# Kernel optimization log

Measured on AMD Instinct MI355X. Metric: run time of the kernel, lower is better.

## Reference

```python
"""Hybrid decoder trunk: 4 layers of a macaron block whose token-mixing sub-layer runs
parallel head groups (Hymba-style): differential attention heads (Diff-Transformer) and
multi-scale causal pooling channel groups (PoolFormer-style), sharing one combined input
projection and one output projection.

Input  x: (BATCH, SEQ, D_MODEL) float32
Output   : (BATCH, SEQ, D_MODEL) float32
"""
import math
import jax, jax.numpy as jnp
from jax import lax

D_MODEL = 1024
BATCH = 1
SEQ = 16384
DEPTH = 4

MIX_WIDTH = D_MODEL
ATTN_WIDTH = MIX_WIDTH // 2
POOL_WIDTH = MIX_WIDTH - ATTN_WIDTH
DIFF_HEAD_DIM = 64
N_DIFF_HEADS = ATTN_WIDTH // (2 * DIFF_HEAD_DIM)
N_POOL_GROUPS = 4
POOL_GROUP_WIDTH = POOL_WIDTH // N_POOL_GROUPS
POOL_WINDOWS = (2, 4, 8, 16)
D_FF = ((8 * D_MODEL // 3 + 255) // 256) * 256
IN_WIDTH = 3 * ATTN_WIDTH + POOL_WIDTH
ROPE_THETA = 10000.0
Q_BLOCK = 128
NORM_EPS = 1e-6


def rms_norm(x, g):
    xf = x.astype(jnp.float32)
    y = xf * lax.rsqrt(jnp.mean(xf * xf, axis=-1, keepdims=True) + NORM_EPS)
    return (y * g.astype(jnp.float32)).astype(x.dtype)


def swiglu(h, w_gate, w_up, w_down):
    return (jax.nn.silu(h @ w_gate) * (h @ w_up)) @ w_down


def rope_tables(seq, dim):
    inv_freq = ROPE_THETA ** (-jnp.arange(0, dim, 2, dtype=jnp.float32) / dim)
    ang = jnp.arange(seq, dtype=jnp.float32)[:, None] * inv_freq[None, :]
    ang = jnp.concatenate([ang, ang], axis=-1)
    return jnp.cos(ang), jnp.sin(ang)


def apply_rope(t, cos, sin):
    half = t.shape[-1] // 2
    t1, t2 = t[..., :half], t[..., half:]
    rot = jnp.concatenate([-t2, t1], axis=-1)
    c = cos[None, :, None, None, :]
    s = sin[None, :, None, None, :]
    return (t.astype(jnp.float32) * c + rot.astype(jnp.float32) * s).astype(t.dtype)


def diff_attention(q, k, v, lam):
    """Causal differential attention swept over 128-query blocks.
    q, k: (B, S, H, 2, d) (maps 1 and 2), v: (B, S, H, 2d), lam: scalar.
    Returns (B, S, H, 2d) = (softmax(Q1K1^T) - lam * softmax(Q2K2^T)) V."""
    B, S, H, _, d = q.shape
    nb = S // Q_BLOCK
    scale = d ** -0.5
    kt = jnp.transpose(k, (0, 2, 3, 1, 4))
    vt = jnp.transpose(v, (0, 2, 1, 3))
    qb = (q * scale).reshape(B, nb, Q_BLOCK, H, 2, d).transpose(1, 0, 3, 4, 2, 5)
    key_pos = jnp.arange(S, dtype=jnp.int32)
    starts = jnp.arange(nb, dtype=jnp.int32) * Q_BLOCK

    def block(args):
        q_blk, start = args
        s = jnp.einsum('bhcqd,bhckd->bhcqk', q_blk, kt).astype(jnp.float32)
        q_pos = start + jnp.arange(Q_BLOCK, dtype=jnp.int32)
        mask = key_pos[None, :] <= q_pos[:, None]
        s = jnp.where(mask, s, -jnp.inf)
        p = jax.nn.softmax(s, axis=-1)
        a = p[:, :, 0] - lam * p[:, :, 1]
        return jnp.einsum('bhqk,bhke->bhqe', a.astype(v.dtype), vt)

    out = lax.map(block, (qb, starts))
    return out.transpose(1, 0, 3, 2, 4).reshape(B, S, H, 2 * d)


def pool_mixer(u, w, scale):
    """Multi-scale causal pooling: group g averages over a trailing window POOL_WINDOWS[g]
    (cumulative-sum form, count excludes positions before 0), minus the token itself,
    then a per-group linear map and a per-channel scale. u: (B, S, POOL_WIDTH)."""
    B, S, _ = u.shape
    ug = u.reshape(B, S, N_POOL_GROUPS, POOL_GROUP_WIDTH).astype(jnp.float32)
    cs = jnp.cumsum(ug, axis=1)
    cs = jnp.concatenate([jnp.zeros_like(cs[:, :1]), cs], axis=1)
    pos = jnp.arange(S, dtype=jnp.int32)[:, None]
    win = jnp.array(POOL_WINDOWS, dtype=jnp.int32)[None, :]
    lo = jnp.maximum(pos + 1 - win, 0)
    grp = jnp.arange(N_POOL_GROUPS, dtype=jnp.int32)[None, :]
    window_sum = cs[:, 1:] - cs[:, lo, grp]
    count = jnp.minimum(pos + 1, win).astype(jnp.float32)
    diff = (window_sum / count[None, :, :, None] - ug).astype(u.dtype)
    y = jnp.einsum('bsgc,gce->bsge', diff, w).reshape(B, S, POOL_WIDTH)
    return y * scale


def setup_inputs(seed: int = 0) -> dict:
    key = jax.random.key(seed)
    ks = jax.random.split(key, 24)
    f32 = jnp.float32

    def normal(k, shape, s):
        return jax.random.normal(k, shape, dtype=f32) * s

    def gain(k, shape):
        return 1.0 + normal(k, shape, 0.02)

    return {
        "x": normal(ks[0], (BATCH, SEQ, D_MODEL), 1.0),
        "ffn1_norm": gain(ks[1], (DEPTH, D_MODEL)),
        "ffn1_w_gate": normal(ks[2], (DEPTH, D_MODEL, D_FF), D_MODEL ** -0.5),
        "ffn1_w_up": normal(ks[3], (DEPTH, D_MODEL, D_FF), D_MODEL ** -0.5),
        "ffn1_w_down": normal(ks[4], (DEPTH, D_FF, D_MODEL), D_FF ** -0.5),
        "mix_norm": gain(ks[5], (DEPTH, D_MODEL)),
        "w_in": normal(ks[6], (DEPTH, D_MODEL, IN_WIDTH), D_MODEL ** -0.5),
        "lambda_q1": normal(ks[7], (DEPTH, DIFF_HEAD_DIM), 0.1),
        "lambda_k1": normal(ks[8], (DEPTH, DIFF_HEAD_DIM), 0.1),
        "lambda_q2": normal(ks[9], (DEPTH, DIFF_HEAD_DIM), 0.1),
        "lambda_k2": normal(ks[10], (DEPTH, DIFF_HEAD_DIM), 0.1),
        "subln_gain": gain(ks[11], (DEPTH, 2 * DIFF_HEAD_DIM)),
        "pool_w": normal(ks[12], (DEPTH, N_POOL_GROUPS, POOL_GROUP_WIDTH, POOL_GROUP_WIDTH), POOL_GROUP_WIDTH ** -0.5),
        "pool_scale": gain(ks[13], (DEPTH, POOL_WIDTH)),
        "w_out": normal(ks[14], (DEPTH, MIX_WIDTH, D_MODEL), MIX_WIDTH ** -0.5),
        "ffn2_norm": gain(ks[15], (DEPTH, D_MODEL)),
        "ffn2_w_gate": normal(ks[16], (DEPTH, D_MODEL, D_FF), D_MODEL ** -0.5),
        "ffn2_w_up": normal(ks[17], (DEPTH, D_MODEL, D_FF), D_MODEL ** -0.5),
        "ffn2_w_down": normal(ks[18], (DEPTH, D_FF, D_MODEL), D_FF ** -0.5),
        "final_norm": gain(ks[19], (D_MODEL,)),
    }


def reference(x, ffn1_norm, ffn1_w_gate, ffn1_w_up, ffn1_w_down, mix_norm, w_in,
              lambda_q1, lambda_k1, lambda_q2, lambda_k2, subln_gain, pool_w, pool_scale,
              w_out, ffn2_norm, ffn2_w_gate, ffn2_w_up, ffn2_w_down, final_norm):
    B, S, _ = x.shape
    H, d = N_DIFF_HEADS, DIFF_HEAD_DIM
    cos, sin = rope_tables(S, d)

    for l in range(DEPTH):
        h = rms_norm(x, ffn1_norm[l])
        x = x + 0.5 * swiglu(h, ffn1_w_gate[l], ffn1_w_up[l], ffn1_w_down[l])

        h = rms_norm(x, mix_norm[l])
        proj = h @ w_in[l]
        q = proj[..., :ATTN_WIDTH].reshape(B, S, H, 2, d)
        k = proj[..., ATTN_WIDTH:2 * ATTN_WIDTH].reshape(B, S, H, 2, d)
        v = proj[..., 2 * ATTN_WIDTH:3 * ATTN_WIDTH].reshape(B, S, H, 2 * d)
        u = proj[..., 3 * ATTN_WIDTH:]

        q = apply_rope(q, cos, sin)
        k = apply_rope(k, cos, sin)
        lam_init = 0.8 - 0.6 * math.exp(-0.3 * l)
        lam = (jnp.exp(jnp.sum(lambda_q1[l].astype(jnp.float32) * lambda_k1[l].astype(jnp.float32)))
               - jnp.exp(jnp.sum(lambda_q2[l].astype(jnp.float32) * lambda_k2[l].astype(jnp.float32)))
               + lam_init)
        o = diff_attention(q, k, v, lam)
        o = rms_norm(o, subln_gain[l]) * (1.0 - lam_init)
        o = o.reshape(B, S, ATTN_WIDTH)

        p = pool_mixer(u, pool_w[l], pool_scale[l])

        x = x + jnp.concatenate([o, p], axis=-1) @ w_out[l]

        h = rms_norm(x, ffn2_norm[l])
        x = x + 0.5 * swiglu(h, ffn2_w_gate[l], ffn2_w_up[l], ffn2_w_down[l])

    return rms_norm(x, final_norm)
```

## Files before the change

### kernel.hip

```cpp
#include <hip/hip_runtime.h>
#include <hip/hip_cooperative_groups.h>
#include <cstdio>
#include <cstdint>
namespace cg = cooperative_groups;
namespace pg8 {
#define PG8_LAS __attribute__((address_space(3)))
typedef unsigned short bf16_t;
typedef short bf16x8 __attribute__((ext_vector_type(8)));
typedef float f32x4 __attribute__((ext_vector_type(4)));
typedef unsigned u32x4 __attribute__((ext_vector_type(4)));
constexpr int BM = 256, BK = 64, HALF = 128, HTB = HALF * BK * 2  , STAGE_BYTES = 8 * HTB, NXCD = 8, WGM = 8;

__host__ __device__ __forceinline__ int lds_byte(int r, int c) { const int st = (r >> 4) * 2 + (c >> 5), rr = r & 15, cc = c & 31, ob = rr * 64 + cc * 2; return st * 1024 + (ob ^ (((ob >> 9) & 1) << 5)); }
__host__ __device__ __forceinline__ void stage_rc(int b, int& R, int& C) { const int st = b / 1024, sb = b % 1024, swz = sb ^ (((sb >> 9) & 1) << 5); R = (st >> 1) * 16 + swz / 64; C = (st & 1) * 32 + (swz % 64) / 2; }
__host__ __device__ __forceinline__ int perm32(int rho) { const int n = rho >> 4, i = rho & 15; return 8 * (i >> 2) + 4 * n + (i & 3); }

struct Unit { int pm, pn; };
struct Gemm { const bf16_t* A; const bf16_t* Bt; int M, N, K; };

struct StaticOrder {
    int nM, nN, nwg, G, c;
    __host__ __device__ void init(int M, int N, int G_, int c_) { nM = M / BM; nN = N / BM; nwg = nM * nN; G = G_; c = c_; }
    __host__ __device__ bool next(int i, Unit& u) const {
        const long L = (long)i * G + c; if (L >= nwg) return false;
// ... 14 lines not shown
    const f32x2 s = (v * v) * (-0.72134752044f);
    f32x2 e; e.x = __builtin_amdgcn_exp2f(s.x); e.y = __builtin_amdgcn_exp2f(s.y);
    const f32x2 m = v * (q * e), r = v - m;
    f32x2 o; o.x = v.x < 0.f ? m.x : r.x; o.y = v.y < 0.f ? m.y : r.y; return o;
}

template <int ACT  > struct EpiBf16 {
    static constexpr bool PERM = true, AFTER_DRAIN = false; static_assert(ACT == 0 || ACT == 1, "EpiBf16: ACT is 0 (none) or 1 (gelu_pk)");
    bf16_t* O; int ldc; const float* bias; int split_cols; size_t split_stride; float scale0;
    __device__ __forceinline__ void operator()(const f32x4 (&acc)[2][2][4][2], const Unit& u, int wr, int wc, int fr, int fq) const {
        const int row0 = u.pm * BM + wr * 64 + fr; int colt = u.pn * BM; bf16_t* base = O;
        float sc = 1.f; if (split_cols) { const int t = colt / split_cols; base += (size_t)t * split_stride; colt -= t * split_cols; if (t == 0) sc = scale0; }
        const int col0 = colt + wc * 32 + 8 * fq, bcol0 = u.pn * BM + wc * 32 + 8 * fq;
        f32x4 bv[2][2];
#pragma unroll
        for (int bj = 0; bj < 2; ++bj)
#pragma unroll
            for (int n = 0; n < 2; ++n) bv[bj][n] = bias ? *(const f32x4*)(bias + bcol0 + bj * HALF + 4 * n) : (f32x4){0.f, 0.f, 0.f, 0.f};
#pragma unroll
        for (int ai = 0; ai < 2; ++ai)
#pragma unroll
            for (int m = 0; m < 4; ++m) { bf16_t* rowp = base + (size_t)(row0 + ai * HALF + m * 16) * ldc + col0;
#pragma unroll
                for (int bj = 0; bj < 2; ++bj) { f32x4 v0 = acc[ai][bj][m][0] + bv[bj][0], v1 = acc[ai][bj][m][1] + bv[bj][1];
                    if (ACT == 1) { f32x2 a = gelu_pk((f32x2){v0[0], v0[1]}), b = gelu_pk((f32x2){v0[2], v0[3]}), c = gelu_pk((f32x2){v1[0], v1[1]}), d = gelu_pk((f32x2){v1[2], v1[3]});
                        v0 = (f32x4){a.x, a.y, b.x, b.y}; v1 = (f32x4){c.x, c.y, d.x, d.y}; }
                    v0 = v0 * sc; v1 = v1 * sc; u32x4 w; w.x = cvt_pk_bf16(v0[0], v0[1]); w.y = cvt_pk_bf16(v0[2], v0[3]); w.z = cvt_pk_bf16(v1[0], v1[1]); w.w = cvt_pk_bf16(v1[2], v1[3]);
                    *(u32x4*)(rowp + bj * HALF) = w; } }
    }
};
__device__ __forceinline__ float rs_from_ss(const float* p) { const f32x4 a = ((const f32x4*)p)[0], b = ((const f32x4*)p)[1], c = ((const f32x4*)p)[2], d = ((const f32x4*)p)[3];
    const float ss = (((a[0] + a[1]) + (a[2] + a[3])) + ((b[0] + b[1]) + (b[2] + b[3]))) + (((c[0] + c[1]) + (c[2] + c[3])) + ((d[0] + d[1]) + (d[2] + d[3])));
    return __builtin_amdgcn_rsqf(ss * (1.0f / 1024.0f) + 1e-6f); }
#define EPI_ROW_SCALES(rs_, rowss_, row0_) do { f32x4 q_[8]; \
    _Pragma("unroll") for (int i_ = 0; i_ < 8; ++i_) q_[i_] = *(const f32x4*)((rowss_) + (size_t)((row0_) + (i_ >> 2) * HALF + (i_ & 3) * 16) * 16 + fq * 4); \
    _Pragma("unroll") for (int i_ = 0; i_ < 8; ++i_) { float s_ = (q_[i_][0] + q_[i_][1]) + (q_[i_][2] + q_[i_][3]); s_ += __shfl_xor(s_, 16); s_ += __shfl_xor(s_, 32); \
        rs_[i_] = __builtin_amdgcn_rsqf(s_ * (1.0f / 1024.0f) + 1e-6f); } } while (0)
struct EpiGateUp {
    static constexpr bool PERM = true, AFTER_DRAIN = false;
    bf16_t* H; const float* rowss;
    __device__ __forceinline__ void operator()(const f32x4 (&acc)[2][2][4][2], const Unit& u, int wr, int wc, int fr, int fq) const {
        const int row0 = u.pm * BM + wr * 64 + fr; const int col0 = u.pn * HALF + wc * 32 + 8 * fq;
        float rs[8]; EPI_ROW_SCALES(rs, rowss, row0);
#pragma unroll
        for (int ai = 0; ai < 2; ++ai)
#pragma unroll
            for (int m = 0; m < 4; ++m) { const int row = row0 + ai * HALF + m * 16; const float r = rs[ai * 4 + m];
                float hv[8];
#pragma unroll
                for (int n = 0; n < 2; ++n)
#pragma unroll
                    for (int e = 0; e < 4; ++e) { const float g = acc[ai][0][m][n][e] * r, up = acc[ai][1][m][n][e] * r;
                        const float sg = g * __builtin_amdgcn_rcpf(1.0f + __builtin_amdgcn_exp2f(g * -1.4426950408889634f)); hv[n * 4 + e] = sg * up; }
                u32x4 w; w.x = cvt_pk_bf16(hv[0], hv[1]); w.y = cvt_pk_bf16(hv[2], hv[3]); w.z = cvt_pk_bf16(hv[4], hv[5]); w.w = cvt_pk_bf16(hv[6], hv[7]);
                *(u32x4*)(H + (size_t)row * 2816 + col0) = w; }
    }
};
struct EpiResid {
    static constexpr bool PERM = true, AFTER_DRAIN = false;
    typedef __attribute__((address_space(1))) float gf32; typedef __attribute__((address_space(1))) f32x4 gf32x4;
    const gf32* xin; gf32* xout; bf16_t* xb; float* rowss_next; float alpha;
    __device__ __forceinline__ void operator()(const f32x4 (&acc)[2][2][4][2], const Unit& u, int wr, int wc, int fr, int fq) const {
        const int row0 = u.pm * BM + wr * 64 + fr; const int col0 = u.pn * BM + wc * 32 + 8 * fq;
        f32x4 b0[8], b1[8];
#define EPR_LD(B, dst) do { _Pragma("unroll") for (int mm = 0; mm < 2; ++mm) _Pragma("unroll") for (int bj = 0; bj < 2; ++bj) { \
            const size_t off = (size_t)(row0 + ((B) >> 1) * HALF + (((B) & 1) * 2 + mm) * 16) * 1024 + col0 + bj * HALF; \
            dst[mm * 4 + bj * 2] = *(const gf32x4*)(xin + off); dst[mm * 4 + bj * 2 + 1] = *(const gf32x4*)(xin + off + 4); } } while (0)
#define EPR_ST(B, src) do { _Pragma("unroll") for (int mm = 0; mm < 2; ++mm) { const int ai = (B) >> 1, m = ((B) & 1) * 2 + mm; const int row = row0 + ai * HALF + m * 16; float ss = 0.f; \
            _Pragma("unroll") for (int bj = 0; bj < 2; ++bj) { const size_t off = (size_t)row * 1024 + col0 + bj * HALF; \
                const f32x4 v0 = src[mm * 4 + bj * 2] + acc[ai][bj][m][0] * alpha, v1 = src[mm * 4 + bj * 2 + 1] + acc[ai][bj][m][1] * alpha; \
                *(gf32x4*)(xout + off) = v0; *(gf32x4*)(xout + off + 4) = v1; \
                ss += (v0[0] * v0[0] + v0[1] * v0[1]) + (v0[2] * v0[2] + v0[3] * v0[3]) + (v1[0] * v1[0] + v1[1] * v1[1]) + (v1[2] * v1[2] + v1[3] * v1[3]); \
                u32x4 w; w.x = cvt_pk_bf16(v0[0], v0[1]); w.y = cvt_pk_bf16(v0[2], v0[3]); w.z = cvt_pk_bf16(v1[0], v1[1]); w.w = cvt_pk_bf16(v1[2], v1[3]); \
                *(u32x4*)(xb + off) = w; } \
            ss += __shfl_xor(ss, 16); ss += __shfl_xor(ss, 32); \
            if (fq == 0) rowss_next[(size_t)row * 16 + u.pn * 4 + wc] = ss; } } while (0)
        EPR_LD(0, b0); EPR_LD(1, b1); __builtin_amdgcn_sched_barrier(0);
        EPR_ST(0, b0); __builtin_amdgcn_sched_barrier(0); EPR_LD(2, b0); __builtin_amdgcn_sched_barrier(0);
        EPR_ST(1, b1); __builtin_amdgcn_sched_barrier(0); EPR_LD(3, b1); __builtin_amdgcn_sched_barrier(0);
        EPR_ST(2, b0); __builtin_amdgcn_sched_barrier(0);
        EPR_ST(3, b1);
#undef EPR_LD
#undef EPR_ST
    }
};
struct EpiQKVU {
    static constexpr bool PERM = true, AFTER_DRAIN = false;
    bf16_t* O; const float* rowss; const float* rope;
    __device__ __forceinline__ void operator()(const f32x4 (&acc)[2][2][4][2], const Unit& u, int wr, int wc, int fr, int fq) const {
        const int row0 = u.pm * BM + wr * 64 + fr; const int col0 = u.pn * BM + wc * 32 + 8 * fq; const int sec = u.pn >> 1;
        const int j0 = 16 * (wc & 1) + 4 * fq;
        float rs[8]; EPI_ROW_SCALES(rs, rowss, row0);
#pragma unroll
        for (int ai = 0; ai < 2; ++ai) {
            f32x4 cs[4][2];
#pragma unroll
            for (int m = 0; m < 4; ++m) { cs[m][0] = (f32x4){1.f, 0.f, 1.f, 0.f}; cs[m][1] = cs[m][0];
                if (sec < 2) { const f32x4* rp = (const f32x4*)(rope + ((size_t)(row0 + ai * HALF + m * 16) * 32 + j0) * 2); cs[m][0] = rp[0]; cs[m][1] = rp[1]; } }
#pragma unroll
            for (int m = 0; m < 4; ++m) { const int row = row0 + ai * HALF + m * 16; float r = rs[ai * 4 + m]; if (sec == 0) r *= 0.125f * 1.4426950408889634f;
                const f32x4 cs0 = cs[m][0], cs1 = cs[m][1];
#pragma unroll
                for (int bj = 0; bj < 2; ++bj) { const f32x4 v0 = acc[ai][bj][m][0] * r, v1 = acc[ai][bj][m][1] * r;
                    const float o0 = v0[0] * cs0[0] - v0[1] * cs0[1], o1 = v0[1] * cs0[0] + v0[0] * cs0[1];
                    const float o2 = v0[2] * cs0[2] - v0[3] * cs0[3], o3 = v0[3] * cs0[2] + v0[2] * cs0[3];
                    const float o4 = v1[0] * cs1[0] - v1[1] * cs1[1], o5 = v1[1] * cs1[0] + v1[0] * cs1[1];
                    const float o6 = v1[2] * cs1[2] - v1[3] * cs1[3], o7 = v1[3] * cs1[2] + v1[2] * cs1[3];
                    u32x4 w; w.x = cvt_pk_bf16(o0, o1); w.y = cvt_pk_bf16(o2, o3); w.z = cvt_pk_bf16(o4, o5); w.w = cvt_pk_bf16(o6, o7);
                    *(u32x4*)(O + (size_t)row * 2112 + col0 + bj * HALF) = w; } } }
    }
};

template <class Epi, class Sched, bool ALIGN_EPI = false, bool SP2 = false>
__device__ __forceinline__ void gemm_phase(PG8_LAS unsigned char* lds, const Gemm g, const Sched& S, const Epi& E) {
    int tid_ = threadIdx.x; asm volatile("" : "+v"(tid_));
    const int tid = tid_, wid = __builtin_amdgcn_readfirstlane(tid >> 6), lane = tid & 63, wr = wid >> 2, wc = wid & 3, fr = lane & 15, fq = lane >> 4;
// ... 308 lines not shown
  #undef PKW
  #undef MX3
}
constexpr int ATTN_LDS_BYTES=LDS_BYTES;
struct AttnTensors { const bf16* Q; const bf16* K; const bf16* V; bf16* O; };
struct AttnUnit { int hc; int qb; };
struct StaticOrder {
  int vcu, G, bx;
  __device__ __forceinline__ StaticOrder(int grid,int block):vcu((grid%8==0)?(block%8)*(grid/8)+block/8:block),G(grid),bx(block){}
  __device__ __forceinline__ bool next(int i,AttnUnit&u)const{
    if(G==256){ if(i>=2)return false; const int s=vcu&31; u.hc=vcu>>5; u.qb=(i==0)?63-s:s; return true; }
    const int idx=i*G+bx; if(idx>=8*NQB)return false; u.hc=idx&7; u.qb=NQB-1-(idx>>3); return true; }
};
template<class Sched,int THRL=8> __device__ __forceinline__ void attn_phase(char*lds,const AttnTensors&T,const Sched&S){
  AttnUnit u;
  for(int i=0;S.next(i,u);++i){ const int h=u.hc>>1,c=u.hc&1;
    attn_unit<THRL>(u.qb,T.Q+h*128+c*64,T.K+h*128+c*64,T.V+h*128,T.O+u.hc*128,lds); }
}
#undef SBAR
#undef WAIT_BAR
}
constexpr int NWAVES = 8;
constexpr int M = 16384, D = 1024, FF = 2816, NGU = 2 * FF, NIN = 2048, DEPTH = 4;
constexpr size_t MiB = 1u << 20;
constexpr size_t WS_ROWSS = 1 * MiB;
constexpr size_t WS_ROPE = 2 * MiB;
constexpr size_t WS_XB = 8 * MiB;
constexpr size_t WS_H = 40 * MiB;
constexpr size_t WS_QKVU = 40 * MiB;
constexpr size_t WS_OBUF = 108 * MiB;
constexpr size_t WS_CAT = 140 * MiB;
constexpr size_t WS_W = 172 * MiB;
constexpr size_t OFF_GU1 = 0, OFF_DN1 = 11 * MiB, OFF_IN = 16 * MiB + 512 * 1024, OFF_OUT = 20 * MiB + 512 * 1024, OFF_GU2 = 22 * MiB + 512 * 1024, OFF_DN2 = 33 * MiB + 512 * 1024, W_LAYER = 39 * MiB;
constexpr size_t WS_END = WS_W + DEPTH * W_LAYER;
static_assert(attn_body::ATTN_LDS_BYTES <= 147392 && (size_t)NGU * D * 2 == 11 * MiB && (size_t)D * FF * 2 == 5 * MiB + 512 * 1024 && WS_H + (size_t)M * FF * 2 <= WS_CAT && WS_ROWSS + 16 * (size_t)M * 4 <= WS_ROPE && WS_ROPE + (size_t)M * 64 * 4 <= WS_XB, "ws map");
constexpr int LDS_BYTES = 147456;

#define LAS __attribute__((address_space(3)))
typedef unsigned short bf16;
typedef unsigned v4u __attribute__((ext_vector_type(4)));
typedef unsigned v2u __attribute__((ext_vector_type(2)));
typedef float f32x4 __attribute__((ext_vector_type(4)));
#define LDS_WAIT() asm volatile("s_waitcnt lgkmcnt(0)" ::: "memory")
__device__ __forceinline__ unsigned f2bf(float f) { unsigned u = __builtin_bit_cast(unsigned, f); return (u + 0x7fffu + ((u >> 16) & 1u)) >> 16; }
__device__ __forceinline__ unsigned pk2(float lo, float hi) { return f2bf(lo) | (f2bf(hi) << 16); }
__device__ __forceinline__ float bflo(unsigned w) { return __builtin_bit_cast(float, w << 16); }
__device__ __forceinline__ float bfhi(unsigned w) { return __builtin_bit_cast(float, w & 0xffff0000u); }
__device__ __forceinline__ float wave_sum(float v) {
#pragma unroll
    for (int o = 1; o < 64; o <<= 1) v += __shfl_xor(v, o);
    return v;
}
struct TrDesc { const float* W; const float* gk; bf16* WT; int N, k0, n0, Kd, rbase, rstride; };
__device__ __forceinline__ void tr_load(const TrDesc& d, int lane, f32x4 (&v)[8]) {
    const int kblk = lane & 7, n4 = lane >> 3;
    const float* src = d.W + (size_t)(d.k0 + 8 * kblk) * d.N + d.n0 + 4 * n4;
#pragma unroll
    for (int i = 0; i < 8; ++i) v[i] = __builtin_nontemporal_load((const f32x4*)(src + (size_t)i * d.N));
}
__device__ __forceinline__ void tr_store(const TrDesc& d, int lane, f32x4 (&v)[8]) {
    const int kblk = lane & 7, n4 = lane >> 3;
    if (d.gk) { const f32x4 g0 = *(const f32x4*)(d.gk + d.k0 + 8 * kblk), g1 = *(const f32x4*)(d.gk + d.k0 + 8 * kblk + 4);
#pragma unroll
        for (int i = 0; i < 4; ++i) { v[i] = v[i] * g0[i]; v[4 + i] = v[4 + i] * g1[i]; } }
#pragma unroll
    for (int e = 0; e < 4; ++e) { v4u o; o.x = pk2(v[0][e], v[1][e]); o.y = pk2(v[2][e], v[3][e]); o.z = pk2(v[4][e], v[5][e]); o.w = pk2(v[6][e], v[7][e]);
        *(v4u*)(d.WT + (size_t)(d.rbase + (4 * n4 + e) * d.rstride) * d.Kd + d.k0 + 8 * kblk) = o; }
// ... 38 lines not shown
    nloc = mine > 0u ? mine : 1u; nx = cnt > 0u ? cnt : 1u;
}

__device__ __forceinline__ void xcd_barrier(const XcdBarrier& b) {
    asm volatile("s_waitcnt vmcnt(0)" ::: "memory");
    __syncthreads();
    if (threadIdx.x == 0) {
        unsigned* bar = b.bar;
        __builtin_amdgcn_s_waitcnt(0);
        unsigned nloc = b.st[0], nx = b.st[1];
        if (nloc == 0u) { xcd_barrier_complete(bar, b.x, nloc, nx); b.st[0] = nloc; b.st[1] = nx; }
        const unsigned old = xb_add(&bar[XB_XSUB(b.x)], 1u);
        const unsigned gen = old / nloc;
        if (old + 1u == (gen + 1u) * nloc) {
            __builtin_amdgcn_fence(__ATOMIC_RELEASE, "agent");
            asm volatile("s_waitcnt vmcnt(0)" ::: "memory");
            const unsigned og = xb_add(&bar[XB_TOP], 1u);
            const unsigned tg = og / nx;
            if (og + 1u == (tg + 1u) * nx) xb_add(&bar[XB_TOPGEN], 1u);
            else XB_SPIN(xb_ld(&bar[XB_TOPGEN]) == tg, bar);
            __builtin_amdgcn_fence(__ATOMIC_ACQUIRE, "agent");
            xb_add(&bar[XB_XGEN(b.x)], 1u);
            asm volatile("s_waitcnt vmcnt(0)" ::: "memory");
        } else {
            XB_SPIN(xb_ld(&bar[XB_XGEN(b.x)]) == gen, bar);
            __builtin_amdgcn_fence(__ATOMIC_ACQUIRE, "agent");
            asm volatile("s_waitcnt vmcnt(0)" ::: "memory");
        }
    }
    __syncthreads();
}

struct Args { const float* in[20]; float* out; unsigned char* wsp; };
typedef __attribute__((address_space(1))) unsigned char* gptr_t;
__device__ __forceinline__ gptr_t fresh_ptr(unsigned char* p) { asm volatile("" : "+s"(p)); return (gptr_t)p; }

__global__ void __launch_bounds__(NWAVES * 64, 2) hymba_fwd(Args args) {
    extern __shared__ __attribute__((aligned(16))) unsigned char lds[];
    LAS unsigned char* L = (LAS unsigned char*)lds;
    const int tid = threadIdx.x, lane = tid & 63, wave = __builtin_amdgcn_readfirstlane(tid >> 6);
    const int G = gridDim.x, bx = blockIdx.x;
    const int gw = bx * NWAVES + wave, NGW = G * NWAVES;
    const int gtid = bx * (NWAVES * 64) + tid, NT = G * NWAVES * 64;
#define ws (fresh_ptr(args.wsp))
#define rowss ((float*)(unsigned char*)(ws + WS_ROWSS))
#define rope ((float*)(unsigned char*)(ws + WS_ROPE))
#define XB ((bf16*)(unsigned char*)(ws + WS_XB))
#define HB ((bf16*)(unsigned char*)(ws + WS_H))
#define QKVU ((bf16*)(unsigned char*)(ws + WS_QKVU))
#define OBUF ((bf16*)(unsigned char*)(ws + WS_OBUF))
#define CAT ((bf16*)(unsigned char*)(ws + WS_CAT))
#define xout ((float*)(unsigned char*)fresh_ptr((unsigned char*)args.out))
    { volatile LAS unsigned* st0 = (volatile LAS unsigned*)(L + 147392); if (tid < 2) st0[tid] = 0u; }
    __syncthreads();
    const XcdBarrier gbar = xcd_barrier_post((unsigned*)args.wsp, (volatile LAS unsigned*)(L + 147392));

    {
        constexpr int IT_G = 16 * 88, IT_D = 44 * 32, IT_IN = 16 * 64, IT_OUT = 8 * 32, IT_LAYER = 4 * IT_G + 2 * IT_D + IT_IN + IT_OUT;
        static_assert(IT_G == IT_D, "item decode");
#define TR_DECODE(d_, it_) do { const int l = (it_) / IT_LAYER; int r = (it_) % IT_LAYER; unsigned char* wlc_ = (unsigned char*)(ws + WS_W + (size_t)l * W_LAYER); \
            if (r < 6 * IT_G) { \
                const int f = r / (3 * IT_G), q = r % (3 * IT_G), kind = q / IT_G, i = q % IT_G; \
                if (kind < 2) { const int kb = i / 88, nb = i % 88, n0 = 32 * nb; \
                    d_ = TrDesc{args.in[(f ? 16 : 2) + kind] + (size_t)l * D * FF, args.in[f ? 15 : 1] + l * D, (bf16*)(wlc_ + (f ? OFF_GU2 : OFF_GU1)), FF, 64 * kb, n0, D, (n0 >> 7) * 256 + kind * 128 + (n0 & 127), 1}; } \
                else { const int kb = i / 32, nb = i % 32; \
                    d_ = TrDesc{args.in[f ? 18 : 4] + (size_t)l * FF * D, nullptr, (bf16*)(wlc_ + (f ? OFF_DN2 : OFF_DN1)), D, 64 * kb, 32 * nb, FF, 32 * nb, 1}; } \
            } else { r -= 6 * IT_G; \
                if (r < IT_IN) { const int kb = r / 64, nb = r % 64, n0 = 32 * nb; int rbase = n0, rstride = 1; \
                    if (n0 < 1024) { const int d0 = n0 & 63; rbase = (n0 - d0) + (d0 ? 1 : 0); rstride = 2; } \
                    d_ = TrDesc{args.in[6] + (size_t)l * D * NIN, args.in[5] + l * D, (bf16*)(wlc_ + OFF_IN), NIN, 64 * kb, n0, D, rbase, rstride}; } \
                else { r -= IT_IN; const int kb = r / 32, nb = r % 32; \
                    d_ = TrDesc{args.in[14] + (size_t)l * D * D, nullptr, (bf16*)(wlc_ + OFF_OUT), D, 64 * kb, 32 * nb, D, 32 * nb, 1}; } \
            } } while (0)
        if (gw < DEPTH * IT_LAYER) { int it = gw; TrDesc d0; TR_DECODE(d0, it); f32x4 va[8]; tr_load(d0, lane, va);
            for (;;) { const int itn = it + NGW; const bool has = itn < DEPTH * IT_LAYER; TrDesc d1 = d0; f32x4 vb[8];
#pragma unroll
                for (int i = 0; i < 8; ++i) vb[i] = (f32x4){0.f, 0.f, 0.f, 0.f};
                if (has) { TR_DECODE(d1, itn); tr_load(d1, lane, vb); }
                tr_store(d0, lane, va); if (!has) break;
                d0 = d1; it = itn;
#pragma unroll
                for (int i = 0; i < 8; ++i) va[i] = vb[i]; } }
#undef TR_DECODE
        for (int it = gw; it < DEPTH * 1024; it += NGW) {
            const int l = it >> 10, r = it & 1023, g = r >> 8, cb = (r >> 4) & 15, nb = r & 15, c0 = cb * 8, n = nb * 64 + lane;
            const float* pw = args.in[12] + ((size_t)(l * 4 + g) * 128 + c0) * 128; const float* ps = args.in[13] + l * 512 + g * 128;
            const float* wo = args.in[14] + (size_t)l * D * D + (size_t)(512 + g * 128) * D + n;
            float a[8];
#pragma unroll
            for (int j = 0; j < 8; ++j) a[j] = 0.f;
            for (int e = 0; e < 128; ++e) { const float w = wo[(size_t)e * D] * ps[e];
#pragma unroll
                for (int j = 0; j < 8; ++j) a[j] += pw[j * 128 + e] * w; }
            v4u o; o.x = pk2(a[0], a[1]); o.y = pk2(a[2], a[3]); o.z = pk2(a[4], a[5]); o.w = pk2(a[6], a[7]);
            *(v4u*)((bf16*)(unsigned char*)(ws + WS_W + (size_t)l * W_LAYER + OFF_OUT) + (size_t)n * D + 512 + g * 128 + c0) = o;
        }
        for (int i = gtid; i < M * 32; i += NT) { const int s = i >> 5, j = i & 31; const float inv = (float)pow(10000.0, -(double)j / 32.0); const float ang = (float)s * inv;
            const double a = (double)ang; rope[2 * i] = (float)cos(a); rope[2 * i + 1] = (float)sin(a); }
        for (int m = gw; m < M; m += NGW) { const f32x4* xr = (const f32x4*)(args.in[0] + (size_t)m * D) + lane; f32x4 v[4]; float s = 0.f;
#pragma unroll
            for (int j = 0; j < 4; ++j) { v[j] = xr[64 * j]; s += (v[j].x * v[j].x + v[j].y * v[j].y) + (v[j].z * v[j].z + v[j].w * v[j].w); }
            s = wave_sum(s); if (lane < 16) rowss[(size_t)m * 16 + lane] = (lane == 0) ? s : 0.f;
            v2u* o8 = (v2u*)(XB + (size_t)m * D) + lane;
#pragma unroll
            for (int j = 0; j < 4; ++j) { v2u w; w.x = pk2(v[j].x, v[j].y); w.y = pk2(v[j].z, v[j].w); o8[64 * j] = w; } }
    }
    cg::this_grid().sync();


    for (int step = 0; step < 3 * DEPTH; ++step) {
        const int l = step / 3, kind = step % 3;
#define wl ((unsigned char*)(ws + WS_W + (size_t)l * W_LAYER))
        if (kind != 1) {
            const int f = kind >> 1;
            { pg8::Gemm g{XB, (const bf16*)(wl + (f ? OFF_GU2 : OFF_GU1)), M, NGU, D}; pg8::StaticOrder S; S.init(M, NGU, G, bx);
              pg8::EpiGateUp E{HB, rowss};
              pg8::gemm_phase<pg8::EpiGateUp, pg8::StaticOrder, PG8_ALIGN, PG8_SP2>(L, g, S, E); }
            xcd_barrier(gbar);
            { pg8::Gemm g{HB, (const bf16*)(wl + (f ? OFF_DN2 : OFF_DN1)), M, D, FF}; pg8::StaticOrder S; S.init(M, D, G, bx);
              pg8::EpiResid E{(const pg8::EpiResid::gf32*)fresh_ptr((unsigned char*)((step == 0) ? args.in[0] : args.out)), (pg8::EpiResid::gf32*)fresh_ptr((unsigned char*)args.out), XB, rowss, 0.5f};
              pg8::gemm_phase<pg8::EpiResid, pg8::StaticOrder, PG8_ALIGN, PG8_SP2>(L, g, S, E); }
            xcd_barrier(gbar);
        } else {
            { pg8::Gemm g{XB, (const bf16*)(wl + OFF_IN), M, NIN, D}; pg8::StaticOrder S; S.init(M, NIN, G, bx);
              pg8::EpiQKVU E{QKVU, rowss, rope};
              pg8::gemm_phase<pg8::EpiQKVU, pg8::StaticOrder, PG8_ALIGN, PG8_SP2>(L, g, S, E); }
            xcd_barrier(gbar);
            { const attn_body::AttnTensors AT{(const attn_body::bf16*)QKVU, (const attn_body::bf16*)(QKVU + 512), (const attn_body::bf16*)(QKVU + 1024), (attn_body::bf16*)OBUF};
              const attn_body::StaticOrder S(G, bx);
              attn_body::attn_phase<attn_body::StaticOrder>((char*)lds, AT, S); }
            xcd_barrier(gbar);
            {
                const float li = 0.8f - 0.6f * expf(-0.3f * (float)l);
                const float s1 = wave_sum(args.in[7][l * 64 + lane] * args.in[8][l * 64 + lane]), s2 = wave_sum(args.in[9][l * 64 + lane] * args.in[10][l * 64 + lane]);
                const float lam = expf(s1) - expf(s2) + li;
                const int hd = lane >> 4, j0 = (lane & 15) * 8;
                float gn[8];
#pragma unroll
                for (int j = 0; j < 8; ++j) gn[j] = args.in[11][l * 128 + j0 + j] * (1.0f - li);
                const int win = 2 << hd;
                for (int mc = gw; mc < M / 8; mc += NGW) { float wsum[8];
                  for (int mr = 0; mr < 8; ++mr) { const int m = mc * 8 + mr;
                    const v4u a = *(const v4u*)(OBUF + (size_t)m * 1024 + hd * 256 + j0), b = *(const v4u*)(OBUF + (size_t)m * 1024 + hd * 256 + 128 + j0);
                    float o[8];
                    o[0] = bflo(a.x) - lam * bflo(b.x); o[1] = bfhi(a.x) - lam * bfhi(b.x); o[2] = bflo(a.y) - lam * bflo(b.y); o[3] = bfhi(a.y) - lam * bfhi(b.y);
                    o[4] = bflo(a.z) - lam * bflo(b.z); o[5] = bfhi(a.z) - lam * bfhi(b.z); o[6] = bflo(a.w) - lam * bflo(b.w); o[7] = bfhi(a.w) - lam * bfhi(b.w);
                    float ss = 0.f;
#pragma unroll
                    for (int j = 0; j < 8; ++j) ss += o[j] * o[j];
                    ss += __shfl_xor(ss, 1); ss += __shfl_xor(ss, 2); ss += __shfl_xor(ss, 4); ss += __shfl_xor(ss, 8);
                    const float rr = __builtin_amdgcn_rsqf(ss * (1.0f / 128.0f) + 1e-6f);
                    v4u w; w.x = pk2(o[0] * rr * gn[0], o[1] * rr * gn[1]); w.y = pk2(o[2] * rr * gn[2], o[3] * rr * gn[3]); w.z = pk2(o[4] * rr * gn[4], o[5] * rr * gn[5]); w.w = pk2(o[6] * rr * gn[6], o[7] * rr * gn[7]);
                    *(v4u*)(CAT + (size_t)m * 1024 + hd * 128 + j0) = w;
                    const bf16* up = QKVU + (size_t)m * 2112 + 1536 + hd * 128 + j0;
                    const v4u u0 = *(const v4u*)up;
                    const float us[8] = {bflo(u0.x), bfhi(u0.x), bflo(u0.y), bfhi(u0.y), bflo(u0.z), bfhi(u0.z), bflo(u0.w), bfhi(u0.w)};
                    float sm[8];
                    if (mr == 0) {
                        v4u ut[15]; float wt[15];
#pragma unroll
                        for (int j = 0; j < 8; ++j) sm[j] = us[j];
#pragma unroll
                        for (int t = 1; t < 16; ++t) { const bool ok = (t < win) && (m - t >= 0); ut[t - 1] = *(const v4u*)(up - (size_t)(ok ? t : 0) * 2112); wt[t - 1] = ok ? 1.0f : 0.0f; }
#pragma unroll
                        for (int t = 0; t < 15; ++t) { const float w = wt[t];
                            sm[0] += w * bflo(ut[t].x); sm[1] += w * bfhi(ut[t].x); sm[2] += w * bflo(ut[t].y); sm[3] += w * bfhi(ut[t].y); sm[4] += w * bflo(ut[t].z); sm[5] += w * bfhi(ut[t].z); sm[6] += w * bflo(ut[t].w); sm[7] += w * bfhi(ut[t].w); }
                    } else {
                        const bool dr = (m - win >= 0); const v4u ud = *(const v4u*)(up - (size_t)(dr ? win : 0) * 2112); const float wd = dr ? 1.0f : 0.0f;
                        sm[0] = wsum[0] + us[0] - wd * bflo(ud.x); sm[1] = wsum[1] + us[1] - wd * bfhi(ud.x); sm[2] = wsum[2] + us[2] - wd * bflo(ud.y); sm[3] = wsum[3] + us[3] - wd * bfhi(ud.y);
                        sm[4] = wsum[4] + us[4] - wd * bflo(ud.z); sm[5] = wsum[5] + us[5] - wd * bfhi(ud.z); sm[6] = wsum[6] + us[6] - wd * bflo(ud.w); sm[7] = wsum[7] + us[7] - wd * bfhi(ud.w);
                    }
#pragma unroll
                    for (int j = 0; j < 8; ++j) wsum[j] = sm[j];
                    const float ic = 1.0f / (float)((m + 1 < win) ? (m + 1) : win);
                    v4u d; d.x = pk2(sm[0] * ic - us[0], sm[1] * ic - us[1]); d.y = pk2(sm[2] * ic - us[2], sm[3] * ic - us[3]); d.z = pk2(sm[4] * ic - us[4], sm[5] * ic - us[5]); d.w = pk2(sm[6] * ic - us[6], sm[7] * ic - us[7]);
                    *(v4u*)(CAT + (size_t)m * 1024 + 512 + hd * 128 + j0) = d;
                  }
                }
            }
            xcd_barrier(gbar);
            { pg8::Gemm g{CAT, (const bf16*)(wl + OFF_OUT), M, D, D}; pg8::StaticOrder S; S.init(M, D, G, bx);
              pg8::EpiResid E{(const pg8::EpiResid::gf32*)fresh_ptr((unsigned char*)args.out), (pg8::EpiResid::gf32*)fresh_ptr((unsigned char*)args.out), XB, rowss, 1.0f};
              pg8::gemm_phase<pg8::EpiResid, pg8::StaticOrder, PG8_ALIGN, PG8_SP2>(L, g, S, E); }
            xcd_barrier(gbar);
        }
    }
    for (int m = gw; m < M; m += NGW) { f32x4* xr = (f32x4*)(xout + (size_t)m * D) + lane; const f32x4* gr = (const f32x4*)args.in[19] + lane;
        const float r = pg8::rs_from_ss(rowss + (size_t)m * 16);
#pragma unroll
        for (int j = 0; j < 4; ++j) { const f32x4 v = xr[64 * j], gg = gr[64 * j]; xr[64 * j] = v * r * gg; } }
}

#undef wl
#undef ws
#undef rowss
#undef rope
#undef XB
#undef HB
#undef QKVU
#undef OBUF
#undef CAT
#undef xout
extern "C" void kernel_launch(void* const* d_in, const int* in_sizes, int n_in, void* d_out, int out_size, void* d_ws, size_t ws_size, hipStream_t stream) {
    static int grid_blocks = 0;
    if (grid_blocks == 0) {
        if (n_in != 20 || out_size != M * D || ws_size < WS_END) { fprintf(stderr, "kernel_launch: unexpected shapes (n_in %d out %d ws %zu, need %zu)\n", n_in, out_size, ws_size, (size_t)WS_END); grid_blocks = -1; return; }
        int dev = 0, cus = 0, per_cu = 0;
        (void)hipGetDevice(&dev); (void)hipDeviceGetAttribute(&cus, hipDeviceAttributeMultiprocessorCount, dev);
        if (hipFuncSetAttribute((const void*)hymba_fwd, hipFuncAttributeMaxDynamicSharedMemorySize, LDS_BYTES) != hipSuccess) { fprintf(stderr, "kernel_launch: hipFuncSetAttribute failed\n"); grid_blocks = -1; return; }
        if (hipOccupancyMaxActiveBlocksPerMultiprocessor(&per_cu, (const void*)hymba_fwd, NWAVES * 64, LDS_BYTES) != hipSuccess || per_cu < 1) { fprintf(stderr, "kernel_launch: occupancy query says %d\n", per_cu); per_cu = 1; }
        (void)hipGetLastError();
        grid_blocks = cus * per_cu;
    }
    if (grid_blocks < 0) return;
    if (hipMemsetAsync(d_ws, 0, 65536, stream) != hipSuccess) { fprintf(stderr, "kernel_launch: memset failed\n"); return; }
    Args a{};
    for (int i = 0; i < 20; ++i) a.in[i] = (const float*)d_in[i];
    a.out = (float*)d_out; a.wsp = (unsigned char*)d_ws;
    void* kargs[] = {&a};
    hipError_t e = hipLaunchCooperativeKernel((const void*)hymba_fwd, dim3(grid_blocks), dim3(NWAVES * 64), kargs, LDS_BYTES, stream);
    if (e != hipSuccess) fprintf(stderr, "cooperative launch failed: %s (grid %d)\n", hipGetErrorString(e), grid_blocks);
}
```

Baseline: 5.050 ms.

## Store residual stream as bf16 plus bf8 residual instead of fp32

The fp32 residual stream is replaced by a bf16 copy (already kept for GEMM input) plus a bf8 encoding of the rounding error, so each residual epilogue reads and writes 3 bytes per element instead of 4+4 plus the bf16 store. The final norm reconstructs fp32 from both parts. Cross-lane row sums switch from shfl_xor to permlane16/32 swaps. This cuts epilogue memory traffic at the cost of slightly reduced residual precision.

```diff
diff --git a/kernel.hip b/kernel.hip
--- a/kernel.hip
+++ b/kernel.hip
@@ -70,9 +70,13 @@
 __device__ __forceinline__ float rs_from_ss(const float* p) { const f32x4 a = ((const f32x4*)p)[0], b = ((const f32x4*)p)[1], c = ((const f32x4*)p)[2], d = ((const f32x4*)p)[3];
     const float ss = (((a[0] + a[1]) + (a[2] + a[3])) + ((b[0] + b[1]) + (b[2] + b[3]))) + (((c[0] + c[1]) + (c[2] + c[3])) + ((d[0] + d[1]) + (d[2] + d[3])));
     return __builtin_amdgcn_rsqf(ss * (1.0f / 1024.0f) + 1e-6f); }
+__device__ __forceinline__ float sum_fq4(float s) {
+    { auto rr = __builtin_amdgcn_permlane16_swap(__float_as_uint(s), __float_as_uint(s), false, false); s = __uint_as_float(rr[0]) + __uint_as_float(rr[1]); }
+    { auto rr = __builtin_amdgcn_permlane32_swap(__float_as_uint(s), __float_as_uint(s), false, false); s = __uint_as_float(rr[0]) + __uint_as_float(rr[1]); }
+    return s; }
 #define EPI_ROW_SCALES(rs_, rowss_, row0_) do { f32x4 q_[8]; \
     _Pragma("unroll") for (int i_ = 0; i_ < 8; ++i_) q_[i_] = *(const f32x4*)((rowss_) + (size_t)((row0_) + (i_ >> 2) * HALF + (i_ & 3) * 16) * 16 + fq * 4); \
-    _Pragma("unroll") for (int i_ = 0; i_ < 8; ++i_) { float s_ = (q_[i_][0] + q_[i_][1]) + (q_[i_][2] + q_[i_][3]); s_ += __shfl_xor(s_, 16); s_ += __shfl_xor(s_, 32); \
+    _Pragma("unroll") for (int i_ = 0; i_ < 8; ++i_) { float s_ = sum_fq4((q_[i_][0] + q_[i_][1]) + (q_[i_][2] + q_[i_][3])); \
         rs_[i_] = __builtin_amdgcn_rsqf(s_ * (1.0f / 1024.0f) + 1e-6f); } } while (0)
 struct EpiGateUp {
     static constexpr bool PERM = true, AFTER_DRAIN = false;
@@ -94,32 +98,37 @@
                 *(u32x4*)(H + (size_t)row * 2816 + col0) = w; }
     }
 };
-struct EpiResid {
+struct EpiResidBf {
     static constexpr bool PERM = true, AFTER_DRAIN = false;
-    typedef __attribute__((address_space(1))) float gf32; typedef __attribute__((address_space(1))) f32x4 gf32x4;
-    const gf32* xin; gf32* xout; bf16_t* xb; float* rowss_next; float alpha;
+    typedef __attribute__((address_space(1))) u32x4 gu32x4; typedef unsigned u32x2 __attribute__((ext_vector_type(2))); typedef __attribute__((address_space(1))) u32x2 gu32x2;
+    __attribute__((address_space(1))) bf16_t* xb; __attribute__((address_space(1))) unsigned char* xl; float* rowss_next; float alpha;
     __device__ __forceinline__ void operator()(const f32x4 (&acc)[2][2][4][2], const Unit& u, int wr, int wc, int fr, int fq) const {
         const int row0 = u.pm * BM + wr * 64 + fr; const int col0 = u.pn * BM + wc * 32 + 8 * fq;
-        f32x4 b0[8], b1[8];
-#define EPR_LD(B, dst) do { _Pragma("unroll") for (int mm = 0; mm < 2; ++mm) _Pragma("unroll") for (int bj = 0; bj < 2; ++bj) { \
-            const size_t off = (size_t)(row0 + ((B) >> 1) * HALF + (((B) & 1) * 2 + mm) * 16) * 1024 + col0 + bj * HALF; \
-            dst[mm * 4 + bj * 2] = *(const gf32x4*)(xin + off); dst[mm * 4 + bj * 2 + 1] = *(const gf32x4*)(xin + off + 4); } } while (0)
-#define EPR_ST(B, src) do { _Pragma("unroll") for (int mm = 0; mm < 2; ++mm) { const int ai = (B) >> 1, m = ((B) & 1) * 2 + mm; const int row = row0 + ai * HALF + m * 16; float ss = 0.f; \
-            _Pragma("unroll") for (int bj = 0; bj < 2; ++bj) { const size_t off = (size_t)row * 1024 + col0 + bj * HALF; \
-                const f32x4 v0 = src[mm * 4 + bj * 2] + acc[ai][bj][m][0] * alpha, v1 = src[mm * 4 + bj * 2 + 1] + acc[ai][bj][m][1] * alpha; \
-                *(gf32x4*)(xout + off) = v0; *(gf32x4*)(xout + off + 4) = v1; \
+        u32x4 xa[4][2]; u32x2 la[4][2];
+#define EPB_LD(ai_) do { _Pragma("unroll") for (int m = 0; m < 4; ++m) _Pragma("unroll") for (int bj = 0; bj < 2; ++bj) { const size_t off = (size_t)(row0 + (ai_) * HALF + m * 16) * 1024 + col0 + bj * HALF; \
+            xa[m][bj] = *(const gu32x4*)(xb + off); la[m][bj] = *(const gu32x2*)(xl + off); } } while (0)
+#define EPB_ST(ai_) do { _Pragma("unroll") for (int m = 0; m < 4; ++m) { const int row = row0 + (ai_) * HALF + m * 16; float ss = 0.f; \
+            _Pragma("unroll") for (int bj = 0; bj < 2; ++bj) { const u32x4 x = xa[m][bj]; const u32x2 lw = la[m][bj]; const size_t off = (size_t)row * 1024 + col0 + bj * HALF; \
+                const f32x2 l0 = __builtin_amdgcn_cvt_pk_f32_bf8((int)lw.x, false), l1 = __builtin_amdgcn_cvt_pk_f32_bf8((int)lw.x, true), l2 = __builtin_amdgcn_cvt_pk_f32_bf8((int)lw.y, false), l3 = __builtin_amdgcn_cvt_pk_f32_bf8((int)lw.y, true); \
+                const f32x4 a0 = (f32x4){__builtin_bit_cast(float, x.x << 16) + l0.x, __builtin_bit_cast(float, x.x & 0xffff0000u) + l0.y, __builtin_bit_cast(float, x.y << 16) + l1.x, __builtin_bit_cast(float, x.y & 0xffff0000u) + l1.y}; \
+                const f32x4 a1 = (f32x4){__builtin_bit_cast(float, x.z << 16) + l2.x, __builtin_bit_cast(float, x.z & 0xffff0000u) + l2.y, __builtin_bit_cast(float, x.w << 16) + l3.x, __builtin_bit_cast(float, x.w & 0xffff0000u) + l3.y}; \
+                const f32x4 v0 = a0 + acc[ai_][bj][m][0] * alpha, v1 = a1 + acc[ai_][bj][m][1] * alpha; \
                 ss += (v0[0] * v0[0] + v0[1] * v0[1]) + (v0[2] * v0[2] + v0[3] * v0[3]) + (v1[0] * v1[0] + v1[1] * v1[1]) + (v1[2] * v1[2] + v1[3] * v1[3]); \
                 u32x4 w; w.x = cvt_pk_bf16(v0[0], v0[1]); w.y = cvt_pk_bf16(v0[2], v0[3]); w.z = cvt_pk_bf16(v1[0], v1[1]); w.w = cvt_pk_bf16(v1[2], v1[3]); \
-                *(u32x4*)(xb + off) = w; } \
-            ss += __shfl_xor(ss, 16); ss += __shfl_xor(ss, 32); \
+                *(gu32x4*)(xb + off) = w; \
+                int e0 = __builtin_amdgcn_cvt_pk_bf8_f32(v0[0] - __builtin_bit_cast(float, w.x << 16), v0[1] - __builtin_bit_cast(float, w.x & 0xffff0000u), 0, false); \
+                e0 = __builtin_amdgcn_cvt_pk_bf8_f32(v0[2] - __builtin_bit_cast(float, w.y << 16), v0[3] - __builtin_bit_cast(float, w.y & 0xffff0000u), e0, true); \
+                int e1 = __builtin_amdgcn_cvt_pk_bf8_f32(v1[0] - __builtin_bit_cast(float, w.z << 16), v1[1] - __builtin_bit_cast(float, w.z & 0xffff0000u), 0, false); \
+                e1 = __builtin_amdgcn_cvt_pk_bf8_f32(v1[2] - __builtin_bit_cast(float, w.w << 16), v1[3] - __builtin_bit_cast(float, w.w & 0xffff0000u), e1, true); \
+                *(gu32x2*)(xl + off) = (u32x2){(unsigned)e0, (unsigned)e1}; } \
+            ss = sum_fq4(ss); \
             if (fq == 0) rowss_next[(size_t)row * 16 + u.pn * 4 + wc] = ss; } } while (0)
-        EPR_LD(0, b0); EPR_LD(1, b1); __builtin_amdgcn_sched_barrier(0);
-        EPR_ST(0, b0); __builtin_amdgcn_sched_barrier(0); EPR_LD(2, b0); __builtin_amdgcn_sched_barrier(0);
-        EPR_ST(1, b1); __builtin_amdgcn_sched_barrier(0); EPR_LD(3, b1); __builtin_amdgcn_sched_barrier(0);
-        EPR_ST(2, b0); __builtin_amdgcn_sched_barrier(0);
-        EPR_ST(3, b1);
-#undef EPR_LD
-#undef EPR_ST
+        EPB_LD(0); __builtin_amdgcn_sched_barrier(0);
+        EPB_ST(0); __builtin_amdgcn_sched_barrier(0);
+        EPB_LD(1); __builtin_amdgcn_sched_barrier(0);
+        EPB_ST(1);
+#undef EPB_LD
+#undef EPB_ST
     }
 };
 struct EpiQKVU {
@@ -494,7 +503,8 @@
 constexpr size_t WS_CAT = 140 * MiB;
 constexpr size_t WS_W = 172 * MiB;
 constexpr size_t OFF_GU1 = 0, OFF_DN1 = 11 * MiB, OFF_IN = 16 * MiB + 512 * 1024, OFF_OUT = 20 * MiB + 512 * 1024, OFF_GU2 = 22 * MiB + 512 * 1024, OFF_DN2 = 33 * MiB + 512 * 1024, W_LAYER = 39 * MiB;
-constexpr size_t WS_END = WS_W + DEPTH * W_LAYER;
+constexpr size_t WS_XL = WS_W + DEPTH * W_LAYER;
+constexpr size_t WS_END = WS_XL + (size_t)M * D;
 static_assert(attn_body::ATTN_LDS_BYTES <= 147392 && (size_t)NGU * D * 2 == 11 * MiB && (size_t)D * FF * 2 == 5 * MiB + 512 * 1024 && WS_H + (size_t)M * FF * 2 <= WS_CAT && WS_ROWSS + 16 * (size_t)M * 4 <= WS_ROPE && WS_ROPE + (size_t)M * 64 * 4 <= WS_XB, "ws map");
 constexpr int LDS_BYTES = 147456;
 
@@ -599,6 +609,7 @@
 }
 
 struct Args { const float* in[20]; float* out; unsigned char* wsp; };
+__device__ __forceinline__ int fresh_lane() { int l; asm volatile("v_mbcnt_lo_u32_b32 %0, -1, 0\n\tv_mbcnt_hi_u32_b32 %0, -1, %0" : "=v"(l)); return l; }
 typedef __attribute__((address_space(1))) unsigned char* gptr_t;
 __device__ __forceinline__ gptr_t fresh_ptr(unsigned char* p) { asm volatile("" : "+s"(p)); return (gptr_t)p; }
 
@@ -620,7 +631,7 @@
 #define xout ((float*)(unsigned char*)fresh_ptr((unsigned char*)args.out))
     { volatile LAS unsigned* st0 = (volatile LAS unsigned*)(L + 147392); if (tid < 2) st0[tid] = 0u; }
     __syncthreads();
-    const XcdBarrier gbar = xcd_barrier_post((unsigned*)args.wsp, (volatile LAS unsigned*)(L + 147392));
+    (void)xcd_barrier_post((unsigned*)args.wsp, (volatile LAS unsigned*)(L + 147392));
 
     {
         constexpr int IT_G = 16 * 88, IT_D = 44 * 32, IT_IN = 16 * 64, IT_OUT = 8 * 32, IT_LAYER = 4 * IT_G + 2 * IT_D + IT_IN + IT_OUT;
@@ -670,7 +681,9 @@
             s = wave_sum(s); if (lane < 16) rowss[(size_t)m * 16 + lane] = (lane == 0) ? s : 0.f;
             v2u* o8 = (v2u*)(XB + (size_t)m * D) + lane;
 #pragma unroll
-            for (int j = 0; j < 4; ++j) { v2u w; w.x = pk2(v[j].x, v[j].y); w.y = pk2(v[j].z, v[j].w); o8[64 * j] = w; } }
+            for (int j = 0; j < 4; ++j) { v2u w; w.x = pk2(v[j].x, v[j].y); w.y = pk2(v[j].z, v[j].w); o8[64 * j] = w;
+                int e = __builtin_amdgcn_cvt_pk_bf8_f32(v[j].x - bflo(w.x), v[j].y - bfhi(w.x), 0, false); e = __builtin_amdgcn_cvt_pk_bf8_f32(v[j].z - bflo(w.y), v[j].w - bfhi(w.y), e, true);
+                ((unsigned*)(unsigned char*)(ws + WS_XL + (size_t)m * D))[lane + 64 * j] = (unsigned)e; } }
     }
     cg::this_grid().sync();
 
@@ -683,21 +696,22 @@
             { pg8::Gemm g{XB, (const bf16*)(wl + (f ? OFF_GU2 : OFF_GU1)), M, NGU, D}; pg8::StaticOrder S; S.init(M, NGU, G, bx);
               pg8::EpiGateUp E{HB, rowss};
               pg8::gemm_phase<pg8::EpiGateUp, pg8::StaticOrder, PG8_ALIGN, PG8_SP2>(L, g, S, E); }
-            xcd_barrier(gbar);
+            xcd_barrier(XcdBarrier{(unsigned*)args.wsp, xb_xcc_id(), (volatile LAS unsigned*)(L + 147392)});
             { pg8::Gemm g{HB, (const bf16*)(wl + (f ? OFF_DN2 : OFF_DN1)), M, D, FF}; pg8::StaticOrder S; S.init(M, D, G, bx);
-              pg8::EpiResid E{(const pg8::EpiResid::gf32*)fresh_ptr((unsigned char*)((step == 0) ? args.in[0] : args.out)), (pg8::EpiResid::gf32*)fresh_ptr((unsigned char*)args.out), XB, rowss, 0.5f};
-              pg8::gemm_phase<pg8::EpiResid, pg8::StaticOrder, PG8_ALIGN, PG8_SP2>(L, g, S, E); }
-            xcd_barrier(gbar);
+              pg8::EpiResidBf E{(__attribute__((address_space(1))) bf16*)(ws + WS_XB), (__attribute__((address_space(1))) unsigned char*)(ws + WS_XL), rowss, 0.5f};
+              pg8::gemm_phase<pg8::EpiResidBf, pg8::StaticOrder, PG8_ALIGN, PG8_SP2>(L, g, S, E); }
+            xcd_barrier(XcdBarrier{(unsigned*)args.wsp, xb_xcc_id(), (volatile LAS unsigned*)(L + 147392)});
         } else {
             { pg8::Gemm g{XB, (const bf16*)(wl + OFF_IN), M, NIN, D}; pg8::StaticOrder S; S.init(M, NIN, G, bx);
               pg8::EpiQKVU E{QKVU, rowss, rope};
               pg8::gemm_phase<pg8::EpiQKVU, pg8::StaticOrder, PG8_ALIGN, PG8_SP2>(L, g, S, E); }
-            xcd_barrier(gbar);
+            xcd_barrier(XcdBarrier{(unsigned*)args.wsp, xb_xcc_id(), (volatile LAS unsigned*)(L + 147392)});
             { const attn_body::AttnTensors AT{(const attn_body::bf16*)QKVU, (const attn_body::bf16*)(QKVU + 512), (const attn_body::bf16*)(QKVU + 1024), (attn_body::bf16*)OBUF};
               const attn_body::StaticOrder S(G, bx);
               attn_body::attn_phase<attn_body::StaticOrder>((char*)lds, AT, S); }
-            xcd_barrier(gbar);
+            xcd_barrier(XcdBarrier{(unsigned*)args.wsp, xb_xcc_id(), (volatile LAS unsigned*)(L + 147392)});
             {
+                const int lane = fresh_lane();
                 const float li = 0.8f - 0.6f * expf(-0.3f * (float)l);
                 const float s1 = wave_sum(args.in[7][l * 64 + lane] * args.in[8][l * 64 + lane]), s2 = wave_sum(args.in[9][l * 64 + lane] * args.in[10][l * 64 + lane]);
                 const float lam = expf(s1) - expf(s2) + li;
@@ -745,17 +759,20 @@
                   }
                 }
             }
-            xcd_barrier(gbar);
+            xcd_barrier(XcdBarrier{(unsigned*)args.wsp, xb_xcc_id(), (volatile LAS unsigned*)(L + 147392)});
             { pg8::Gemm g{CAT, (const bf16*)(wl + OFF_OUT), M, D, D}; pg8::StaticOrder S; S.init(M, D, G, bx);
-              pg8::EpiResid E{(const pg8::EpiResid::gf32*)fresh_ptr((unsigned char*)args.out), (pg8::EpiResid::gf32*)fresh_ptr((unsigned char*)args.out), XB, rowss, 1.0f};
-              pg8::gemm_phase<pg8::EpiResid, pg8::StaticOrder, PG8_ALIGN, PG8_SP2>(L, g, S, E); }
-            xcd_barrier(gbar);
+              pg8::EpiResidBf E{(__attribute__((address_space(1))) bf16*)(ws + WS_XB), (__attribute__((address_space(1))) unsigned char*)(ws + WS_XL), rowss, 1.0f};
+              pg8::gemm_phase<pg8::EpiResidBf, pg8::StaticOrder, PG8_ALIGN, PG8_SP2>(L, g, S, E); }
+            xcd_barrier(XcdBarrier{(unsigned*)args.wsp, xb_xcc_id(), (volatile LAS unsigned*)(L + 147392)});
         }
     }
-    for (int m = gw; m < M; m += NGW) { f32x4* xr = (f32x4*)(xout + (size_t)m * D) + lane; const f32x4* gr = (const f32x4*)args.in[19] + lane;
+    { const int lane = fresh_lane();
+    for (int m = gw; m < M; m += NGW) { const v2u* xr = (const v2u*)(XB + (size_t)m * D) + lane; f32x4* xo = (f32x4*)((float*)(unsigned char*)fresh_ptr((unsigned char*)args.out) + (size_t)m * D) + lane; const f32x4* gr = (const f32x4*)args.in[19] + lane;
         const float r = pg8::rs_from_ss(rowss + (size_t)m * 16);
 #pragma unroll
-        for (int j = 0; j < 4; ++j) { const f32x4 v = xr[64 * j], gg = gr[64 * j]; xr[64 * j] = v * r * gg; } }
+        for (int j = 0; j < 4; ++j) { const v2u w = xr[64 * j]; const f32x4 gg = gr[64 * j]; const int e = (int)((const unsigned*)(unsigned char*)(ws + WS_XL + (size_t)m * D))[lane + 64 * j];
+            const pg8::f32x2 la = __builtin_amdgcn_cvt_pk_f32_bf8(e, false), lb = __builtin_amdgcn_cvt_pk_f32_bf8(e, true);
+            const f32x4 v = (f32x4){bflo(w.x) + la.x, bfhi(w.x) + la.y, bflo(w.y) + lb.x, bfhi(w.y) + lb.y}; xo[64 * j] = v * r * gg; } } }
 }
 
 #undef wl
```

After: 4.985 ms. About the same (-1.3%).
